# Kernel optimization log

Measured on AMD Instinct MI355X. Metric: run time of the kernel, lower is better.

The kernel has to match this reference:

```python
"""One inference step of a 1-layer hybrid streaming encoder (chunk-causal, CHUNK=64 frames).

Layer: adaLN-modulated RMSNorm -> parallel token mixers on the same normalised input
(A: HGRN2 gated linear recurrence with state expansion; B: chunked attention over own chunk
+ 8 previous chunks with a learned clipped relative-position bias), each branch projected to
D_MODEL, merged by per-channel sigmoid gates from the input, one output projection, gated residual;
then adaLN-modulated RMSNorm -> SwiGLU FFN, gated residual. Final RMSNorm.

Inputs:
  x_prompt (BATCH, SEQ, D_MODEL), x_sample (DEC_BATCH, DEC_SEQ, D_MODEL)
  c_prompt (BATCH, D_MODEL), c_sample (DEC_BATCH, D_MODEL)
  state_hgrn (DEPTH, DEC_BATCH, H_A, DK_A, DV_A)            recurrent matrix state of mixer A
  cache_k, cache_v (DEPTH, DEC_BATCH, min(WINDOW, PAST_LEN), H_B, DH_B)  newest rows of mixer B
  weights (leading DEPTH axis), norm_final (D_MODEL,)
Returns the tuple
  (y_prompt (BATCH, SEQ, D_MODEL),
   y_sample (DEC_BATCH, DEC_SEQ, D_MODEL),
   state_hgrn_prompt (DEPTH, BATCH, H_A, DK_A, DV_A),
   cache_k_prompt, cache_v_prompt (DEPTH, BATCH, min(WINDOW, SEQ), H_B, DH_B),
   state_hgrn_sample (DEPTH, DEC_BATCH, H_A, DK_A, DV_A),
   cache_k_sample, cache_v_sample (DEPTH, DEC_BATCH, DEC_SEQ, H_B, DH_B))
"""
import jax, jax.numpy as jnp
from jax import lax
import numpy as np

D_MODEL = 1024
BATCH = 2
SEQ = 16384
DEPTH = 1
DEC_BATCH = 32
DEC_SEQ = 64
PAST_LEN = 2048

CHUNK = 64
H_A = 4
DK_A = 128
DV_A = 128
K_A = H_A * DK_A
V_A = H_A * DV_A
H_B = 8
DH_B = 64
W_B = H_B * DH_B
N_PAST_CHUNKS = 8
WINDOW = N_PAST_CHUNKS * CHUNK
REL_CLIP = 128
NUM_REL = CHUNK + REL_CLIP
D_FF = -(-8 * D_MODEL // (3 * 256)) * 256
SPLIT_SIZES = [K_A, K_A, V_A, V_A, W_B, W_B, W_B, D_MODEL, D_MODEL]
IN_COLS = int(sum(SPLIT_SIZES))
EPS = 1e-6
NEG = -1e30


def rmsnorm(x, g):
    xf = x.astype(jnp.float32)
    y = xf * lax.rsqrt(jnp.mean(xf * xf, axis=-1, keepdims=True) + EPS) * g.astype(jnp.float32)
    return y.astype(x.dtype)


def hgrn2_recurrence(q, logf, k, v, s0):
    b, l = q.shape[:2]
    c = CHUNK if l % CHUNK == 0 else l
    n = l // c

    def to_chunks(t):
        return t.reshape(b, n, c, *t.shape[2:]).swapaxes(0, 1)

    tri = jnp.tril(jnp.ones((c, c), dtype=bool))

    def step(s, inp):
        qc, lfc, kc, vc = inp
        cum = jnp.cumsum(lfc, axis=1)
        tot = cum[:, -1]
        ref = cum[:, c // 2][:, None]
        a = jnp.einsum('bthk,bshk->bhts', qc * jnp.exp(cum - ref), kc * jnp.exp(ref - cum))
        a = jnp.where(tri, a, 0.0)
        o = (jnp.einsum('bhts,bshv->bthv', a, vc)
             + jnp.einsum('bthk,bhkv->bthv', qc * jnp.exp(cum), s))
        s_new = (jnp.exp(tot)[..., None] * s
                 + jnp.einsum('bshk,bshv->bhkv', kc * jnp.exp(tot[:, None] - cum), vc))
        return s_new, o

    s_fin, o = lax.scan(step, s0, (to_chunks(q), to_chunks(logf), to_chunks(k), to_chunks(v)))
    o = o.swapaxes(0, 1).reshape(b, l, *o.shape[3:])
    return o, s_fin


def band_attention(q, k, v, q_pos, k_pos, rel_bias):
    s = jnp.einsum('bqhd,bkhd->bhqk', q, k).astype(jnp.float32) * (DH_B ** -0.5)
    dist = q_pos[:, None] - k_pos[None, :]
    bias = rel_bias.astype(jnp.float32)[:, jnp.clip(dist, -(CHUNK - 1), REL_CLIP) + (CHUNK - 1)]
    qc = (q_pos // CHUNK)[:, None]
    kc = (k_pos // CHUNK)[None, :]
    mask = (k_pos[None, :] >= 0) & (kc <= qc) & (qc - kc <= N_PAST_CHUNKS)
    s = jnp.where(mask[None, None], s + bias[None], NEG)
    p = jax.nn.softmax(s, axis=-1).astype(v.dtype)
    return jnp.einsum('bhqk,bkhd->bqhd', p, v)


def prompt_band_attention(q, k, v, rel_bias):
    b, l, h, d = q.shape
    n = l // CHUNK
    pad = ((0, 0), (WINDOW, 0), (0, 0), (0, 0))
    kp = jnp.pad(k, pad)
    vp = jnp.pad(v, pad)

    def one_chunk(i):
        start = i * CHUNK
        qc = lax.dynamic_slice_in_dim(q, start, CHUNK, axis=1)
        kc = lax.dynamic_slice_in_dim(kp, start, WINDOW + CHUNK, axis=1)
        vc = lax.dynamic_slice_in_dim(vp, start, WINDOW + CHUNK, axis=1)
        q_pos = start + jnp.arange(CHUNK, dtype=jnp.int32)
        k_pos = start - WINDOW + jnp.arange(WINDOW + CHUNK, dtype=jnp.int32)
        return band_attention(qc, kc, vc, q_pos, k_pos, rel_bias)

    o = lax.map(one_chunk, jnp.arange(n, dtype=jnp.int32))
    return o.swapaxes(0, 1).reshape(b, l, h, d)


def mixer(h, lb, w_in, hgrn_out_norm, w_branch_a, rel_bias, w_branch_b, w_out, s0, kv_cache):
    b, l, _ = h.shape
    p = h @ w_in
    qa, fa, ia, ga, qb, kb, vb, gate_a, gate_b = jnp.split(
        p, list(np.cumsum(SPLIT_SIZES)[:-1]), axis=-1)
    f = lb + (1.0 - lb) * jax.nn.sigmoid(fa.astype(jnp.float32))
    logf = jnp.log(f).reshape(b, l, H_A, DK_A)
    k_a = (1.0 - f).reshape(b, l, H_A, DK_A)
    q_a = jax.nn.silu(qa.astype(jnp.float32)).reshape(b, l, H_A, DK_A)
    v_a = ia.astype(jnp.float32).reshape(b, l, H_A, DV_A)
    o_a, s_fin = hgrn2_recurrence(q_a, logf, k_a, v_a, s0.astype(jnp.float32))
    o_a = o_a * lax.rsqrt(jnp.mean(o_a * o_a, axis=-1, keepdims=True) + EPS)
    o_a = (o_a.reshape(b, l, V_A) * hgrn_out_norm.astype(jnp.float32)).astype(h.dtype)
    y_a = (o_a * jax.nn.silu(ga)) @ w_branch_a
    q_b = qb.reshape(b, l, H_B, DH_B)
    k_b = kb.reshape(b, l, H_B, DH_B)
    v_b = vb.reshape(b, l, H_B, DH_B)
    if kv_cache is None:
        o_b = prompt_band_attention(q_b, k_b, v_b, rel_bias)
        keep = min(WINDOW, l)
        k_rows, v_rows = k_b[:, l - keep:], v_b[:, l - keep:]
    else:
        ck, cv = kv_cache
        w = ck.shape[1]
        q_pos = PAST_LEN + jnp.arange(l, dtype=jnp.int32)
        k_pos = jnp.concatenate([PAST_LEN - w + jnp.arange(w, dtype=jnp.int32), q_pos])
        o_b = band_attention(q_b, jnp.concatenate([ck, k_b], axis=1),
                             jnp.concatenate([cv, v_b], axis=1), q_pos, k_pos, rel_bias)
        k_rows, v_rows = k_b, v_b
    y_b = o_b.reshape(b, l, W_B) @ w_branch_b
    y = (jax.nn.sigmoid(gate_a) * y_a + jax.nn.sigmoid(gate_b) * y_b) @ w_out
    return y, s_fin.astype(h.dtype), k_rows, v_rows


def trunk(x, c, states, caches_k, caches_v, w_ada, b_ada, norm_mix, w_in, hgrn_lb_logits,
          hgrn_out_norm, w_branch_a, rel_bias, w_branch_b, w_out, norm_ffn, w_ffn_in,
          w_ffn_out, norm_final):
    b = x.shape[0]
    lb_all = jnp.cumsum(jax.nn.softmax(hgrn_lb_logits.astype(jnp.float32), axis=0), axis=0)
    new_s, new_k, new_v = [], [], []
    for layer in range(DEPTH):
        mod = jax.nn.silu(c) @ w_ada[layer] + b_ada[layer]
        sh1, sc1, g1, sh2, sc2, g2 = jnp.split(mod[:, None, :], 6, axis=-1)
        h = rmsnorm(x, norm_mix[layer]) * (1.0 + sc1) + sh1
        if states is None:
            s0 = jnp.zeros((b, H_A, DK_A, DV_A), jnp.float32)
            kv = None
        else:
            s0 = states[layer]
            kv = (caches_k[layer], caches_v[layer])
        y, s_fin, k_rows, v_rows = mixer(h, lb_all[layer], w_in[layer], hgrn_out_norm[layer],
                                         w_branch_a[layer], rel_bias[layer], w_branch_b[layer],
                                         w_out[layer], s0, kv)
        x = x + g1 * y
        h = rmsnorm(x, norm_ffn[layer]) * (1.0 + sc2) + sh2
        a, u = jnp.split(h @ w_ffn_in[layer], 2, axis=-1)
        x = x + g2 * ((jax.nn.silu(a) * u) @ w_ffn_out[layer])
        new_s.append(s_fin)
        new_k.append(k_rows)
        new_v.append(v_rows)
    return rmsnorm(x, norm_final), jnp.stack(new_s), jnp.stack(new_k), jnp.stack(new_v)


def setup_inputs(seed: int = 0) -> dict:
    key = jax.random.key(seed)
    ks = jax.random.split(key, 24)
    f32 = jnp.float32

    def nrm(k, shape, scale=1.0):
        return jax.random.normal(k, shape, f32) * scale

    cache_rows = min(WINDOW, PAST_LEN)
    return {
        'x_prompt': nrm(ks[0], (BATCH, SEQ, D_MODEL)),
        'x_sample': nrm(ks[1], (DEC_BATCH, DEC_SEQ, D_MODEL)),
        'c_prompt': nrm(ks[2], (BATCH, D_MODEL)),
        'c_sample': nrm(ks[3], (DEC_BATCH, D_MODEL)),
        'state_hgrn': nrm(ks[4], (DEPTH, DEC_BATCH, H_A, DK_A, DV_A), 0.5),
        'cache_k': nrm(ks[5], (DEPTH, DEC_BATCH, cache_rows, H_B, DH_B)),
        'cache_v': nrm(ks[6], (DEPTH, DEC_BATCH, cache_rows, H_B, DH_B)),
        'w_ada': nrm(ks[7], (DEPTH, D_MODEL, 6 * D_MODEL), 0.5 * D_MODEL ** -0.5),
        'b_ada': nrm(ks[8], (DEPTH, 6 * D_MODEL), 0.02),
        'norm_mix': 1.0 + nrm(ks[9], (DEPTH, D_MODEL), 0.05),
        'w_in': nrm(ks[10], (DEPTH, D_MODEL, IN_COLS), D_MODEL ** -0.5),
        'hgrn_lb_logits': nrm(ks[11], (DEPTH + 1, K_A), 0.1),
        'hgrn_out_norm': 1.0 + nrm(ks[12], (DEPTH, V_A), 0.05),
        'w_branch_a': nrm(ks[13], (DEPTH, V_A, D_MODEL), V_A ** -0.5),
        'rel_bias': nrm(ks[14], (DEPTH, H_B, NUM_REL), 0.5),
        'w_branch_b': nrm(ks[15], (DEPTH, W_B, D_MODEL), W_B ** -0.5),
        'w_out': nrm(ks[16], (DEPTH, D_MODEL, D_MODEL), D_MODEL ** -0.5),
        'norm_ffn': 1.0 + nrm(ks[17], (DEPTH, D_MODEL), 0.05),
        'w_ffn_in': nrm(ks[18], (DEPTH, D_MODEL, 2 * D_FF), D_MODEL ** -0.5),
        'w_ffn_out': nrm(ks[19], (DEPTH, D_FF, D_MODEL), D_FF ** -0.5),
        'norm_final': 1.0 + nrm(ks[20], (D_MODEL,), 0.05),
    }


def reference(x_prompt, x_sample, c_prompt, c_sample, state_hgrn, cache_k, cache_v, w_ada, b_ada,
              norm_mix, w_in, hgrn_lb_logits, hgrn_out_norm, w_branch_a, rel_bias, w_branch_b,
              w_out, norm_ffn, w_ffn_in, w_ffn_out, norm_final):
    y_prompt, s_p, k_p, v_p = trunk(x_prompt, c_prompt, None, None, None, w_ada, b_ada, norm_mix,
                                    w_in, hgrn_lb_logits, hgrn_out_norm, w_branch_a, rel_bias,
                                    w_branch_b, w_out, norm_ffn, w_ffn_in, w_ffn_out, norm_final)
    y_sample, s_s, k_s, v_s = trunk(x_sample, c_sample, state_hgrn, cache_k, cache_v, w_ada, b_ada,
                                    norm_mix, w_in, hgrn_lb_logits, hgrn_out_norm, w_branch_a,
                                    rel_bias, w_branch_b, w_out, norm_ffn, w_ffn_in, w_ffn_out,
                                    norm_final)
    return (y_prompt, y_sample, s_p, k_p, v_p, s_s, k_s, v_s)
```

## Files before the change

kernel.hip:

```cpp
#include <hip/hip_runtime.h>
#include <hip/hip_cooperative_groups.h>
#include <cstdio>
#include <cstdint>
namespace cg = cooperative_groups;
#ifndef PROBE_DUP
#define PROBE_DUP 0
#endif

#define DI __device__ __forceinline__
#define LAS __attribute__((address_space(3)))
typedef unsigned short bf16_t;
typedef short bf16x8 __attribute__((ext_vector_type(8)));
typedef float f32x4 __attribute__((ext_vector_type(4)));
typedef float f32x2 __attribute__((ext_vector_type(2)));
typedef float f32x16 __attribute__((ext_vector_type(16)));
typedef unsigned u32x4 __attribute__((ext_vector_type(4)));
typedef unsigned u32x2 __attribute__((ext_vector_type(2)));
typedef __bf16 bf2_t __attribute__((ext_vector_type(2)));

constexpr int D = 1024, TP = 32768, TS = 2048, T = TP + TS, NCH = T / 64, NBATCH = 34;
constexpr int INC = 5632, FF = 2816;
constexpr float EPS = 1e-6f, LOG2E = 1.4426950408889634f;
constexpr size_t OFF_Y = 0, OFF_SP = (size_t)T * D, OFF_KP = OFF_SP + 131072, OFF_VP = OFF_KP + 524288, OFF_SS = OFF_VP + 524288,
                 OFF_KS = OFF_SS + 2097152, OFF_VS = OFF_KS + 1048576, OUT_TOTAL = OFF_VS + 1048576;
constexpr size_t MiB = 1u << 20;
constexpr size_t WS_MOD = 1 * MiB, WS_DEC = 2 * MiB, WS_SC = 4 * MiB, WS_WADA = 5 * MiB, WS_WIN = 17 * MiB, WS_WAB = 28 * MiB, WS_WO = 30 * MiB,
                 WS_WFI = 32 * MiB, WS_WFO = 43 * MiB, WS_H = 50 * MiB, WS_QOB = 118 * MiB, WS_KA = 186 * MiB, WS_VA = 220 * MiB, WS_GA = 254 * MiB,
                 WS_KB = 288 * MiB, WS_VB = 322 * MiB, WS_CUM = 356 * MiB, WS_SST = 424 * MiB, WS_END = 492 * MiB;
constexpr size_t WS_U = WS_H, WS_M = WS_KA, WS_HID = WS_KA, WS_X1B = WS_QOB, WS_X2B = WS_H;
constexpr size_t WS_BAR = 0, BAR_BYTES = 16384;
constexpr int LDS_BYTES = 140 * 1024, LDS_ST_OFF = 136 * 1024;

struct Params {
    const float *x_prompt, *x_sample, *c_prompt, *c_sample, *state, *cache_k, *cache_v, *w_ada, *b_ada, *norm_mix, *w_in, *lb_logits, *out_norm,
                *w_a, *rel_bias, *w_b, *w_out, *norm_ffn, *w_ffn_in, *w_ffn_out, *norm_final;
    float* out; unsigned char* ws;
};

DI int fresh_tid() { int t = threadIdx.x; asm volatile("" : "+v"(t)); return t; }
DI int launder(int v) { asm volatile("" : "+v"(v)); return v; }
DI unsigned pk2(float a, float b) { f32x2 v = {a, b}; bf2_t r = __builtin_convertvector(v, bf2_t); return __builtin_bit_cast(unsigned, r); }
DI float bflo(unsigned u) { return __uint_as_float(u << 16); }
DI float bfhi(unsigned u) { return __uint_as_float(u & 0xffff0000u); }
DI float bf2f(short s) { return __uint_as_float(((unsigned)(unsigned short)s) << 16); }
DI float sigm(float x) { return __builtin_amdgcn_rcpf(1.f + __expf(-x)); }
DI float silu(float x) { return x * sigm(x); }
DI int batch_of(int r) { return r < TP ? (r >> 14) : 2 + ((r - TP) >> 6); }
DI int crow(int reg, int h) { return (reg & 3) + 8 * (reg >> 2) + 4 * h; }
DI bf16x8 pack8(const f32x16& x, int s) {
    u32x4 p; p.x = pk2(x[8 * s], x[8 * s + 1]); p.y = pk2(x[8 * s + 2], x[8 * s + 3]); p.z = pk2(x[8 * s + 4], x[8 * s + 5]); p.w = pk2(x[8 * s + 6], x[8 * s + 7]);
    return __builtin_bit_cast(bf16x8, p);
}
DI bf16x8 pack8f(const float* v) { u32x4 p; p.x = pk2(v[0], v[1]); p.y = pk2(v[2], v[3]); p.z = pk2(v[4], v[5]); p.w = pk2(v[6], v[7]); return __builtin_bit_cast(bf16x8, p); }
DI bf16x8 ident_frag(int ks, int l31, int hf) {
    const int jj = l31 - 16 * ks - 8 * hf; bf16x8 r;
#pragma unroll
    for (int j = 0; j < 8; ++j) r[j] = (j == jj) ? (short)0x3F80 : (short)0;
    return r;
}
#define MFMA32(a, b, c) __builtin_amdgcn_mfma_f32_32x32x16_bf16((a), (b), (c), 0, 0, 0)
DI f32x16 zero16() { f32x16 z;
#pragma unroll
    for (int i = 0; i < 16; ++i) z[i] = 0.f; return z; }

namespace pg8 {
constexpr int BM = 256, BK = 64, HALF = 128, HTB = HALF * BK * 2, STAGE_BYTES = 8 * HTB, NXCD = 8, WGM = 8;
__host__ __device__ __forceinline__ int lds_byte(int r, int c) { const int st = (r >> 4) * 2 + (c >> 5), rr = r & 15, cc = c & 31, ob = rr * 64 + cc * 2; return st * 1024 + (ob ^ (((ob >> 9) & 1) << 5)); }
__host__ __device__ __forceinline__ void stage_rc(int b, int& R, int& C) { const int st = b / 1024, sb = b % 1024, swz = sb ^ (((sb >> 9) & 1) << 5); R = (st >> 1) * 16 + swz / 64; C = (st & 1) * 32 + (swz % 64) / 2; }
__host__ __device__ __forceinline__ int perm32(int rho) { const int n = rho >> 4, i = rho & 15; return 8 * (i >> 2) + 4 * n + (i & 3); }
struct Unit { int pm, pn; };
struct Gemm { const bf16_t* A; const bf16_t* Bt; int M, N, K; };
struct StaticOrder {
    int nM, nN, nwg, G, c;
    __device__ void init(int M, int N, int G_, int c_) { nM = M / BM; nN = N / BM; nwg = nM * nN; G = G_; c = c_; }
    __device__ bool next(int i, Unit& u) const {
        const long L = (long)i * G + c; if (L >= nwg) return false;
        int wgid = (int)L; { const int q = nwg / NXCD, r = nwg % NXCD, xcd = wgid % NXCD, off = wgid / NXCD; wgid = (xcd < r ? xcd * (q + 1) : r * (q + 1) + (xcd - r) * q) + off; }
        const int nig = WGM * nN, gid = wgid / nig, fm = gid * WGM, gsz = (nM - fm) < WGM ? (nM - fm) : WGM;
        u.pm = fm + ((wgid % nig) % gsz); u.pn = (wgid % nig) / gsz; return true;
    }
};
template <class Epi, class Sched, bool ALIGN_EPI = false, bool SP2 = false>
__device__ __forceinline__ void gemm_phase(LAS unsigned char* lds, const Gemm g, const Sched& S, const Epi& E) {
    const int tid = fresh_tid(), wid = __builtin_amdgcn_readfirstlane(tid >> 6), lane = tid & 63, wr = wid >> 2, wc = wid & 3, fr = lane & 15, fq = lane >> 4;
    const int K = g.K, nt = K / BK;
    unsigned voffA[2], voffB[2];
#pragma unroll
    for (int i = 0; i < 2; ++i) { int R, C; stage_rc(tid * 16 + i * 8192, R, C); const int Rb = Epi::PERM ? ((R & ~31) + perm32(R & 31)) : R;
        voffA[i] = (unsigned)(R * K + C) * 2u; voffB[i] = (unsigned)(Rb * K + C) * 2u; }
    const size_t kstep = (size_t)(BK * 2);
    const size_t hstep = (size_t)HALF * K * 2;
    const size_t tstep = 2 * hstep;
    const unsigned ldsw = (unsigned)wid * 1024u;
    const int aoff = lds_byte(wr * 64 + fr, fq * 8), boff = lds_byte(wc * 32 + fr, fq * 8);
#define PG8_SA(b, h) (((b) * 2 + (h)) * HTB)
#define PG8_SB(b, h) ((4 + (b) * 2 + (h)) * HTB)
#define PG8_STAGE(bufoff, gbase, voff) do { _Pragma("unroll") for (int _i = 0; _i < 2; ++_i) \
        __builtin_amdgcn_global_load_lds((const unsigned*)((const char*)(gbase) + (voff)[_i]), (LAS unsigned*)(lds + (bufoff) + ldsw + _i * 8192), 16, 0, 0); } while (0)
#define PG8_LDA(dst, b, h) do { _Pragma("unroll") for (int m = 0; m < 4; ++m) _Pragma("unroll") for (int k = 0; k < 2; ++k) dst[m][k] = *(const LAS bf16x8*)(lds + PG8_SA(b, h) + aoff + m * 2048 + k * 1024); } while (0)
#define PG8_LDB(dst, b, h) do { _Pragma("unroll") for (int n = 0; n < 2; ++n) _Pragma("unroll") for (int k = 0; k < 2; ++k) dst[n][k] = *(const LAS bf16x8*)(lds + PG8_SB(b, h) + boff + n * 2048 + k * 1024); } while (0)
#define PG8_MMA(ai, bj, At, Bt) do { __builtin_amdgcn_s_setprio(1); _Pragma("unroll") for (int m = 0; m < 4; ++m) _Pragma("unroll") for (int n = 0; n < 2; ++n) _Pragma("unroll") for (int k = 0; k < 2; ++k) \
        acc[ai][bj][m][n] = __builtin_amdgcn_mfma_f32_16x16x32_bf16(Bt[n][k], At[m][k], acc[ai][bj][m][n], 0, 0, 0); __builtin_amdgcn_s_setprio(0); } while (0)
#define PG8_WAIT_V(n) asm volatile("s_waitcnt vmcnt(" #n ")" ::: "memory")
#define PG8_WAIT_L(n) asm volatile("s_waitcnt lgkmcnt(" #n ")" ::: "memory")
#define PG8_BAR __builtin_amdgcn_s_barrier()
#define PG8_SCHED __builtin_amdgcn_sched_barrier(0)
    Unit cur, nxt; int ui = 0;
    if (!S.next(0, cur)) return;
    f32x4 acc[2][2][4][2];
#pragma unroll
    for (int a = 0; a < 2; ++a)
#pragma unroll
        for (int b = 0; b < 2; ++b)
#pragma unroll
            for (int m = 0; m < 4; ++m)
#pragma unroll
                for (int n = 0; n < 2; ++n) acc[a][b][m][n] = (f32x4){0.f, 0.f, 0.f, 0.f};
    bf16x8 At[4][2], B0[2][2], B1[2][2];
    const char* cA = (const char*)g.A + (size_t)cur.pm * tstep; const char* cB = (const char*)g.Bt + (size_t)cur.pn * tstep;
    if constexpr (SP2) {
        PG8_STAGE(PG8_SB(0, 0), cB, voffB); PG8_STAGE(PG8_SB(0, 1), cB + hstep, voffB); PG8_STAGE(PG8_SA(0, 0), cA, voffA); PG8_STAGE(PG8_SA(0, 1), cA + hstep, voffA);
        if (wr == 1) PG8_BAR;
        PG8_WAIT_V(2); PG8_BAR;
        PG8_STAGE(PG8_SB(1, 0), cB + kstep, voffB); PG8_STAGE(PG8_SA(1, 0), cA + kstep, voffA); PG8_STAGE(PG8_SB(1, 1), cB + hstep + kstep, voffB);
        PG8_WAIT_V(6); PG8_BAR;
    } else {
        PG8_STAGE(PG8_SB(0, 0), cB, voffB); PG8_STAGE(PG8_SA(0, 0), cA, voffA); PG8_STAGE(PG8_SB(0, 1), cB + hstep, voffB); PG8_STAGE(PG8_SA(0, 1), cA + hstep, voffA);
        if (wr == 1) PG8_BAR;
        PG8_WAIT_V(4); PG8_BAR;
        PG8_STAGE(PG8_SB(1, 0), cB + kstep, voffB); PG8_STAGE(PG8_SA(1, 0), cA + kstep, voffA); PG8_STAGE(PG8_SB(1, 1), cB + hstep + kstep, voffB);
        PG8_WAIT_V(6); PG8_BAR;
    }
// ... 47 lines not shown
                    for (int n = 0; n < 2; ++n) acc[a][b][m][n] = (f32x4){0.f, 0.f, 0.f, 0.f};
        cur = nxt; cA = nA; cB = nB; ++ui;
        if constexpr (ALIGN_EPI) { if (wr == 1) PG8_BAR; }
    }
    PG8_WAIT_V(0);
    if constexpr (!ALIGN_EPI) { if (wr == 0) PG8_BAR; }
    PG8_BAR;
#undef PG8_SA
#undef PG8_SB
#undef PG8_STAGE
#undef PG8_LDA
#undef PG8_LDB
#undef PG8_MMA
#undef PG8_WAIT_V
#undef PG8_WAIT_L
#undef PG8_BAR
#undef PG8_SCHED
}
}
using pg8::Unit;
typedef f32x4 Acc[2][2][4][2];

DI u32x4 pack_row8(const f32x4& v0, const f32x4& v1) { u32x4 w; w.x = pk2(v0[0], v0[1]); w.y = pk2(v0[2], v0[3]); w.z = pk2(v1[0], v1[1]); w.w = pk2(v1[2], v1[3]); return w; }

struct EpiMod {
    static constexpr bool PERM = false, MIDK = false;
    float* mod; const float* bias;
    DI void operator()(Acc& acc, const Unit& u, int wr, int wc, int fr, int fq) const {
        { const int t_ = fresh_tid(); fr = t_ & 15; fq = (t_ >> 4) & 3; }
        if (u.pm != 0 || wr != 0) return;
#pragma unroll
        for (int m = 0; m < 3; ++m) { const int r = 16 * m + fr; if (r < NBATCH) {
#pragma unroll
            for (int bj = 0; bj < 2; ++bj)
#pragma unroll
                for (int n = 0; n < 2; ++n) { const int col = u.pn * 256 + bj * 128 + wc * 32 + n * 16 + 4 * fq;
                    *(f32x4*)(mod + (size_t)r * 6144 + col) = acc[0][bj][m][n] + *(const f32x4*)(bias + col); } } }
    }
};

struct EpiIn {
    static constexpr bool PERM = true, MIDK = false;
    bf16_t *QOB, *KA, *VA, *GA, *KB, *VB, *SGA, *SGB; float *CUM, *DEC; const float* lbl; float* out;
    DI void operator()(Acc& acc, const Unit& u, int wr, int wc, int fr, int fq) const {
        { const int t_ = fresh_tid(); fr = t_ & 15; fq = (t_ >> 4) & 3; }
        const int pn = u.pn, rt = wr * 64 + fr, row0 = u.pm * 256 + rt, cw = wc * 32 + 8 * fq, lane = fq * 16 + fr;
        if (pn >= 14) {
            const size_t o0 = (size_t)row0 * 1024 + (pn - 14) * 128 + cw;
#pragma unroll
            for (int ai = 0; ai < 2; ++ai)
#pragma unroll
                for (int m = 0; m < 4; ++m) { f32x4 r0, r1, b0, b1;
#pragma unroll
                    for (int j = 0; j < 4; ++j) { b0[j] = sigm(acc[ai][1][m][0][j]); b1[j] = sigm(acc[ai][1][m][1][j]);
                        r0[j] = sigm(acc[ai][0][m][0][j]) * __builtin_amdgcn_rcpf(b0[j]); r1[j] = sigm(acc[ai][0][m][1][j]) * __builtin_amdgcn_rcpf(b1[j]); }
                    const size_t o = o0 + (size_t)(ai * 128 + m * 16) * 1024;
                    *(u32x4*)(SGA + o) = pack_row8(r0, r1); *(u32x4*)(SGB + o) = pack_row8(b0, b1); __builtin_amdgcn_sched_barrier(0); }
            return;
        }
        const int seg = pn >> 1, col0 = (pn & 1) * 256 + cw;
        if (seg == 1) {
#pragma unroll
            for (int bj = 0; bj < 2; ++bj) {
                float lb[2][4];
#pragma unroll
                for (int n = 0; n < 2; ++n)
#pragma unroll
                    for (int j = 0; j < 4; ++j) { const int c = col0 + bj * 128 + 4 * n + j; lb[n][j] = __builtin_amdgcn_rcpf(1.f + __expf(lbl[512 + c] - lbl[c])); }
#pragma unroll
                for (int ai = 0; ai < 2; ++ai) {
                    const size_t rbase = (size_t)(u.pm * 256 + ai * 128 + wr * 64 + launder(fr)) * 512 + col0 + bj * 128;
#pragma unroll
                    for (int m = 0; m < 4; ++m) { f32x4 k0, k1;
#pragma unroll
                        for (int j = 0; j < 4; ++j) {
                            float f = lb[0][j] + (1.f - lb[0][j]) * sigm(acc[ai][bj][m][0][j]); k0[j] = 1.f - f; acc[ai][bj][m][0][j] = __logf(f);
                            f = lb[1][j] + (1.f - lb[1][j]) * sigm(acc[ai][bj][m][1][j]); k1[j] = 1.f - f; acc[ai][bj][m][1][j] = __logf(f); }
                        *(u32x4*)(KA + rbase + (size_t)m * 16 * 512) = pack_row8(k0, k1); }
                    __builtin_amdgcn_sched_barrier(0);
#pragma unroll
                    for (int n = 0; n < 2; ++n)
#pragma unroll
                        for (int j = 0; j < 4; ++j) { float carry = 0.f;
#pragma unroll
                            for (int m = 0; m < 4; ++m) { float v = acc[ai][bj][m][n][j];
                                v += __int_as_float(__builtin_amdgcn_update_dpp(0, __float_as_int(v), 0x111, 0xf, 0xf, false));
                                v += __int_as_float(__builtin_amdgcn_update_dpp(0, __float_as_int(v), 0x112, 0xf, 0xf, false));
                                v += __int_as_float(__builtin_amdgcn_update_dpp(0, __float_as_int(v), 0x114, 0xf, 0xf, false));
                                v += __int_as_float(__builtin_amdgcn_update_dpp(0, __float_as_int(v), 0x118, 0xf, 0xf, false));
                                v += carry; carry = __shfl(v, lane | 15); acc[ai][bj][m][n][j] = v; } }
                    __builtin_amdgcn_sched_barrier(0);
#pragma unroll
                    for (int m = 0; m < 4; ++m) { float* cp = CUM + rbase + (size_t)m * 16 * 512; *(f32x4*)cp = acc[ai][bj][m][0]; *(f32x4*)(cp + 4) = acc[ai][bj][m][1]; }
                    if (fr == 15) {
#pragma unroll
                        for (int n = 0; n < 2; ++n) { f32x4 e;
#pragma unroll
                            for (int j = 0; j < 4; ++j) e[j] = __expf(acc[ai][bj][3][n][j]);
                            *(f32x4*)(DEC + (size_t)(u.pm * 4 + ai * 2 + wr) * 512 + col0 + bj * 128 + 4 * n) = e; } }
                    __builtin_amdgcn_sched_barrier(0);
                }
            }
            return;
        }
        bf16_t* dst; int pitch = 512; float* o32 = nullptr;
        switch (seg) {
            case 0: dst = QOB + col0; pitch = 1024; break;
// ... 125 lines not shown
    const int c = lane & 7;
#pragma unroll
    for (int j = 0; j < 4; ++j) { const int n = (lane >> 3) + 8 * j; const LAS float* s = scr + (8 * c) * 33 + n;
        u32x4 o; o.x = pk2(s[0 * 33], s[1 * 33]); o.y = pk2(s[2 * 33], s[3 * 33]); o.z = pk2(s[4 * 33], s[5 * 33]); o.w = pk2(s[6 * 33], s[7 * 33]);
        *(u32x4*)(WT + (size_t)(drow0 + n) * pitch + koff + k0 + 8 * c) = o; }
    asm volatile("s_waitcnt lgkmcnt(0)" ::: "memory");
}
DI void phase_prep(const Params& p, LAS unsigned char* lds) {
    const int tid = fresh_tid(), lane = tid & 63, wave = __builtin_amdgcn_readfirstlane(tid >> 6);
    LAS float* scr = (LAS float*)(lds + wave * 16384);
    const int gw = blockIdx.x * 8 + wave, NGW = gridDim.x * 8;
    unsigned char* ws = p.ws;
    constexpr int I_ADA = 16 * 192, I_IN = 16 * 176, I_A = 8 * 32, I_O = 16 * 32, I_FI = 16 * 176, I_FO = 44 * 32;
    constexpr int NIT = I_ADA + I_IN + 2 * I_A + I_O + I_FI + I_FO;
    for (int it = gw; it < NIT; it += NGW) {
        int r = it;
        if (r < I_ADA) { const int kb = r / 192, nb = r % 192; transpose_item(p.w_ada, 6144, (bf16_t*)(ws + WS_WADA), 1024, 0, 64 * kb, 32 * nb, 32 * nb, scr, lane); continue; } r -= I_ADA;
        if (r < I_IN) { const int kb = r / 176, nb = r % 176, n0 = 32 * nb; int dr = n0;
            if (n0 >= 3584) { const int j = n0 < 4608 ? n0 - 3584 : n0 - 4608; dr = 3584 + 256 * (j >> 7) + (j & 127) + (n0 < 4608 ? 0 : 128); }
            transpose_item(p.w_in, INC, (bf16_t*)(ws + WS_WIN), 1024, 0, 64 * kb, n0, dr, scr, lane); continue; } r -= I_IN;
        if (r < I_A) { const int kb = r / 32, nb = r % 32; transpose_item(p.w_a, 1024, (bf16_t*)(ws + WS_WAB), 1024, 0, 64 * kb, 32 * nb, 32 * nb, scr, lane); continue; } r -= I_A;
        if (r < I_A) { const int kb = r / 32, nb = r % 32; transpose_item(p.w_b, 1024, (bf16_t*)(ws + WS_WAB), 1024, 512, 64 * kb, 32 * nb, 32 * nb, scr, lane); continue; } r -= I_A;
        if (r < I_O) { const int kb = r / 32, nb = r % 32; transpose_item(p.w_out, 1024, (bf16_t*)(ws + WS_WO), 1024, 0, 64 * kb, 32 * nb, 32 * nb, scr, lane); continue; } r -= I_O;
        if (r < I_FI) { const int kb = r / 176, nb = r % 176; const int n0 = 32 * nb; const int j0 = n0 < FF ? n0 : n0 - FF;
            transpose_item(p.w_ffn_in, INC, (bf16_t*)(ws + WS_WFI), 1024, 0, 64 * kb, n0, 256 * (j0 >> 7) + (j0 & 127) + (n0 < FF ? 0 : 128), scr, lane); continue; } r -= I_FI;
        { const int kb = r / 32, nb = r % 32; transpose_item(p.w_ffn_out, 1024, (bf16_t*)(ws + WS_WFO), FF, 0, 64 * kb, 32 * nb, 32 * nb, scr, lane); }
    }
    bf16_t* SC = (bf16_t*)(ws + WS_SC);
    for (int i = blockIdx.x * 512 + tid; i < 256 * 1024 / 2; i += gridDim.x * 512) { const int row = (2 * i) >> 10, col = (2 * i) & 1023; float a = 0.f, b = 0.f;
        if (row < NBATCH) { const float* c = row < 2 ? p.c_prompt + row * D : p.c_sample + (row - 2) * D; a = silu(c[col]); b = silu(c[col + 1]); }
        ((unsigned*)SC)[i] = pk2(a, b); }
}

DI float wave_sum(float v) {
#pragma unroll
    for (int o = 1; o < 64; o <<= 1) v += __shfl_xor(v, o);
    return v;
}
DI void phase_norm_mod(const float* xp, const float* xs, const float* nw, const float* mod, int sh_off, int sc_off, bf16_t* H) {
    const int tid = fresh_tid(), lane = tid & 63, wave = __builtin_amdgcn_readfirstlane(tid >> 6);
    const int gw = blockIdx.x * 8 + wave, NGW = gridDim.x * 8;
    for (int r = gw; r < T; r += NGW) {
        const float* xr = r < TP ? xp + (size_t)r * D : xs + (size_t)(r - TP) * D; const float* mb = mod + (size_t)batch_of(r) * 6144;
        f32x4 v[4]; float s = 0.f;
#pragma unroll
        for (int j = 0; j < 4; ++j) { v[j] = *(const f32x4*)(xr + 4 * lane + 256 * j); s += (v[j][0] * v[j][0] + v[j][1] * v[j][1]) + (v[j][2] * v[j][2] + v[j][3] * v[j][3]); }
        const float rstd = __builtin_amdgcn_rsqf(wave_sum(s) * (1.f / D) + EPS);
#pragma unroll
        for (int j = 0; j < 4; ++j) { const int col = 4 * lane + 256 * j; const f32x4 w = *(const f32x4*)(nw + col), sc = *(const f32x4*)(mb + sc_off + col), sh = *(const f32x4*)(mb + sh_off + col);
            const f32x4 h = v[j] * rstd * w * (sc + 1.f) + sh; u32x2 o; o.x = pk2(h[0], h[1]); o.y = pk2(h[2], h[3]);
            *(u32x2*)(H + (size_t)r * D + col) = o; }
    }
}
DI void phase_norm_mod_b(const bf16_t* xb, const float* nw, const float* mod, int sh_off, int sc_off, bf16_t* H) {
    const int tid = fresh_tid(), lane = tid & 63, wave = __builtin_amdgcn_readfirstlane(tid >> 6);
    const int gw = blockIdx.x * 8 + wave, NGW = gridDim.x * 8;
    for (int r = gw; r < T; r += NGW) {
        const bf16_t* xr = xb + (size_t)r * D; const float* mb = mod + (size_t)batch_of(r) * 6144;
        float v[2][8]; float s = 0.f;
#pragma unroll
        for (int j = 0; j < 2; ++j) { const u32x4 x = *(const u32x4*)(xr + 8 * lane + 512 * j);
#pragma unroll
            for (int i = 0; i < 4; ++i) { v[j][2 * i] = bflo(x[i]); v[j][2 * i + 1] = bfhi(x[i]); s += v[j][2 * i] * v[j][2 * i] + v[j][2 * i + 1] * v[j][2 * i + 1]; } }
        const float rstd = __builtin_amdgcn_rsqf(wave_sum(s) * (1.f / D) + EPS);
#pragma unroll
        for (int j = 0; j < 2; ++j) { const int col = 8 * lane + 512 * j; f32x4 h[2];
#pragma unroll
            for (int q = 0; q < 2; ++q) { const f32x4 w = *(const f32x4*)(nw + col + 4 * q), sc = *(const f32x4*)(mb + sc_off + col + 4 * q), sh = *(const f32x4*)(mb + sh_off + col + 4 * q);
                const f32x4 x = {v[j][4 * q], v[j][4 * q + 1], v[j][4 * q + 2], v[j][4 * q + 3]}; h[q] = x * rstd * w * (sc + 1.f) + sh; }
            *(u32x4*)(H + (size_t)r * D + col) = pack_row8(h[0], h[1]); }
    }
}
DI void phase_final_norm(const bf16_t* xb, float* y, const float* nw) {
    const int tid = fresh_tid(), lane = tid & 63, wave = __builtin_amdgcn_readfirstlane(tid >> 6);
    const int gw = blockIdx.x * 8 + wave, NGW = gridDim.x * 8;
    for (int r = gw; r < T; r += NGW) { const bf16_t* xr = xb + (size_t)r * D; float* yr = y + (size_t)r * D;
        float v[2][8]; float s = 0.f;
#pragma unroll
        for (int j = 0; j < 2; ++j) { const u32x4 x = *(const u32x4*)(xr + 8 * lane + 512 * j);
#pragma unroll
            for (int i = 0; i < 4; ++i) { v[j][2 * i] = bflo(x[i]); v[j][2 * i + 1] = bfhi(x[i]); s += v[j][2 * i] * v[j][2 * i] + v[j][2 * i + 1] * v[j][2 * i + 1]; } }
        const float rstd = __builtin_amdgcn_rsqf(wave_sum(s) * (1.f / D) + EPS);
#pragma unroll
        for (int j = 0; j < 2; ++j) { const int col = 8 * lane + 512 * j;
#pragma unroll
            for (int q = 0; q < 2; ++q) { const f32x4 x = {v[j][4 * q], v[j][4 * q + 1], v[j][4 * q + 2], v[j][4 * q + 3]}; *(f32x4*)(yr + col + 4 * q) = x * rstd * *(const f32x4*)(nw + col + 4 * q); } }
    }
}

DI void hgrn_u_item(const Params& p, int item, int lane) {
    const int c = item >> 5, rem = item & 31, h = rem >> 3, kt = (rem >> 1) & 3, vh = rem & 1, l31 = lane & 31, hf = lane >> 5;
    const float* CUM = (const float*)(p.ws + WS_CUM); const bf16_t* KA = (const bf16_t*)(p.ws + WS_KA); const bf16_t* VA = (const bf16_t*)(p.ws + WS_VA); bf16_t* U = (bf16_t*)(p.ws + WS_U);
    const int kcol = h * 128 + 32 * kt + l31;
    const float tot = CUM[(size_t)(c * 64 + 63) * 512 + kcol];
    bf16x8 kdf[2][2];
#pragma unroll
    for (int st = 0; st < 2; ++st) { f32x16 kd;
#pragma unroll
        for (int r = 0; r < 16; ++r) { const size_t idx = (size_t)(c * 64 + 32 * st + crow(r, hf)) * 512 + kcol; kd[r] = bf2f((short)KA[idx]) * __expf(tot - CUM[idx]); }
        kdf[st][0] = pack8(kd, 0); kdf[st][1] = pack8(kd, 1); }
    const bf16x8 id0 = ident_frag(0, l31, hf), id1 = ident_frag(1, l31, hf);
#pragma unroll
    for (int vtl = 0; vtl < 2; ++vtl) { const int vt = 2 * vh + vtl; f32x16 dacc = zero16();
#pragma unroll
        for (int st = 0; st < 2; ++st) { const bf16_t* vp = VA + (size_t)(c * 64 + 32 * st + l31) * 512 + h * 128 + 32 * vt + 8 * hf;
            f32x16 vx = zero16(); vx = MFMA32(*(const bf16x8*)vp, id0, vx); vx = MFMA32(*(const bf16x8*)(vp + 16), id1, vx);
            dacc = MFMA32(kdf[st][0], pack8(vx, 0), dacc); dacc = MFMA32(kdf[st][1], pack8(vx, 1), dacc); }
        bf16_t* up = U + ((size_t)(c * 4 + h) * 128 + 32 * vt + l31) * 128 + 32 * kt + 4 * hf;
#pragma unroll
        for (int g = 0; g < 4; ++g) { u32x2 o; o.x = pk2(dacc[4 * g], dacc[4 * g + 1]); o.y = pk2(dacc[4 * g + 2], dacc[4 * g + 3]); *(u32x2*)(up + 8 * g) = o; }
    }
}

DI void scan_prompt_item(const Params& p, int item, int lane) {
    const int bh = item >> 5, vq = item & 31, b = bh >> 2, h = bh & 3, kg = lane & 31, vv = lane >> 5;
    const float* __restrict__ DEC = (const float*)(p.ws + WS_DEC); const bf16_t* __restrict__ U = (const bf16_t*)(p.ws + WS_U); bf16_t* __restrict__ SST = (bf16_t*)(p.ws + WS_SST);
    f32x4 S0 = {0.f, 0.f, 0.f, 0.f}, S1 = {0.f, 0.f, 0.f, 0.f};
    const int v0 = 4 * vq + vv, v1 = v0 + 2;
#pragma unroll 16
    for (int n = 0; n < 256; ++n) { const int c = b * 256 + n;
        const f32x4 d = *(const f32x4*)(DEC + (size_t)c * 512 + h * 128 + 4 * kg);
        const size_t o0 = ((size_t)(c * 4 + h) * 128 + v0) * 128 + 4 * kg, o1 = ((size_t)(c * 4 + h) * 128 + v1) * 128 + 4 * kg;
        const u32x2 u0 = *(const u32x2*)(U + o0), u1 = *(const u32x2*)(U + o1);
        u32x2 s; s.x = pk2(S0[0], S0[1]); s.y = pk2(S0[2], S0[3]); *(u32x2*)(SST + o0) = s;
        s.x = pk2(S1[0], S1[1]); s.y = pk2(S1[2], S1[3]); *(u32x2*)(SST + o1) = s;
        S0[0] = d[0] * S0[0] + bflo(u0.x); S0[1] = d[1] * S0[1] + bfhi(u0.x); S0[2] = d[2] * S0[2] + bflo(u0.y); S0[3] = d[3] * S0[3] + bfhi(u0.y);
        S1[0] = d[0] * S1[0] + bflo(u1.x); S1[1] = d[1] * S1[1] + bfhi(u1.x); S1[2] = d[2] * S1[2] + bflo(u1.y); S1[3] = d[3] * S1[3] + bfhi(u1.y);
    }
    float* sp = p.out + OFF_SP + ((size_t)bh * 128 + 4 * kg) * 128;
// ... 223 lines not shown
#endif
#if PROBE_DUP == 10
    GRID_BAR(); GRID_BAR(); GRID_BAR(); GRID_BAR(); GRID_BAR(); GRID_BAR(); GRID_BAR(); GRID_BAR(); GRID_BAR(); GRID_BAR();
#endif
    GRID_BAR();
    { pg8::Gemm g{H, (const bf16_t*)(ws + WS_WIN), T, INC, 1024}; pg8::StaticOrder S; S.init(T, INC, G, bx);
      EpiIn E{(bf16_t*)(ws + WS_QOB), (bf16_t*)(ws + WS_KA), (bf16_t*)(ws + WS_VA), (bf16_t*)(ws + WS_GA), (bf16_t*)(ws + WS_KB), (bf16_t*)(ws + WS_VB),
              (bf16_t*)(p.out), (bf16_t*)(p.out) + (size_t)T * 1024, (float*)(ws + WS_CUM), (float*)(ws + WS_DEC), p.lb_logits, p.out};
      pg8::gemm_phase<EpiIn, pg8::StaticOrder, true, true>(lds, g, S, E);
#if PROBE_DUP == 2
      GRID_BAR(); pg8::gemm_phase<EpiIn, pg8::StaticOrder, true, true>(lds, g, S, E);
#endif
    }
    GRID_BAR();
    { const int tid = fresh_tid(), lane = tid & 63, wave = __builtin_amdgcn_readfirstlane(tid >> 6);
      for (int it = wave * G + bx; it < NCH * 32; it += 8 * G) hgrn_u_item(p, it, lane);
#if PROBE_DUP == 3
      for (int it = wave * G + bx; it < NCH * 32; it += 8 * G) hgrn_u_item(p, it, lane);
#endif
    }
    GRID_BAR();
    {
        const int tid = fresh_tid(), lane = tid & 63, wave = __builtin_amdgcn_readfirstlane(tid >> 6);
        LAS float* biasl = (LAS float*)lds;
        for (int i = tid; i < 8 * 192; i += 512) biasl[i] = p.rel_bias[i] * LOG2E;
        __syncthreads();
#if PROBE_DUP == 4
        if (wave != 0) { const int gw = (wave - 1) * G + bx, NGW = 7 * G; for (int it = gw; it < NCH * 16; it += NGW) attn_item(p, it, lane, biasl, (bf16_t*)(ws + WS_SST), 512); }
        GRID_BAR();
#endif
#if PROBE_DUP == 41
        if (wave == 0) { for (int it = bx; it < 256; it += G) scan_prompt_item(p, it, lane); }
        GRID_BAR();
#endif
        if (wave == 0) { for (int it = bx; it < 256; it += G) scan_prompt_item(p, it, lane); }
        else {
            const int gw = (wave - 1) * G + bx, NGW = 7 * G;
            for (int it = gw; it < 4096; it += NGW) scan_sample_item(p, it, lane);
            for (int it = gw; it < NCH * 16; it += NGW) attn_item(p, it, lane, biasl);
        }
    }
    GRID_BAR();
    { const int tid = fresh_tid(), lane = tid & 63, wave = __builtin_amdgcn_readfirstlane(tid >> 6);
#if PROBE_DUP == 5
      for (int it = wave * G + bx; it < NCH * 8; it += 8 * G) hgrn_out_item(p, it, lane, (bf16_t*)(ws + WS_U));
      GRID_BAR();
#endif
      for (int it = wave * G + bx; it < NCH * 8; it += 8 * G) hgrn_out_item(p, it, lane); }
    GRID_BAR();
    { pg8::Gemm g{(const bf16_t*)(ws + WS_QOB), (const bf16_t*)(ws + WS_WAB), T, 1024, 1024}; pg8::StaticOrder S; S.init(T, 1024, G, bx);
      EpiMerge E{(const bf16_t*)(p.out), (const bf16_t*)(p.out) + (size_t)T * 1024, (bf16_t*)(ws + WS_M)};
      pg8::gemm_phase<EpiMerge, pg8::StaticOrder, true, true>(lds, g, S, E); }
    GRID_BAR();
    { pg8::Gemm g{(const bf16_t*)(ws + WS_M), (const bf16_t*)(ws + WS_WO), T, 1024, 1024}; pg8::StaticOrder S; S.init(T, 1024, G, bx);
      EpiRes<false> E{p.x_prompt, p.x_sample, nullptr, (bf16_t*)(ws + WS_X1B), MOD + 2048}; pg8::gemm_phase<EpiRes<false>, pg8::StaticOrder, true, true>(lds, g, S, E);
#if PROBE_DUP == 7
      GRID_BAR(); pg8::gemm_phase<EpiRes<false>, pg8::StaticOrder, true, true>(lds, g, S, E);
#endif
    }
    GRID_BAR();
    phase_norm_mod_b((const bf16_t*)(ws + WS_X1B), p.norm_ffn, MOD, 3072, 4096, H);
    GRID_BAR();
    { pg8::Gemm g{H, (const bf16_t*)(ws + WS_WFI), T, INC, 1024}; pg8::StaticOrder S; S.init(T, INC, G, bx);
      EpiFfnIn E{(bf16_t*)(ws + WS_HID)}; pg8::gemm_phase<EpiFfnIn, pg8::StaticOrder, true, true>(lds, g, S, E);
#if PROBE_DUP == 9
      GRID_BAR(); pg8::gemm_phase<EpiFfnIn, pg8::StaticOrder, true, true>(lds, g, S, E);
#endif
    }
    GRID_BAR();
    { pg8::Gemm g{(const bf16_t*)(ws + WS_HID), (const bf16_t*)(ws + WS_WFO), T, 1024, FF}; pg8::StaticOrder S; S.init(T, 1024, G, bx);
      EpiRes<true> E{nullptr, nullptr, (const bf16_t*)(ws + WS_X1B), (bf16_t*)(ws + WS_X2B), MOD + 5120}; pg8::gemm_phase<EpiRes<true>, pg8::StaticOrder, true, true>(lds, g, S, E); }
    GRID_BAR();
    phase_final_norm((const bf16_t*)(ws + WS_X2B), p.out, p.norm_final);
}

extern "C" void kernel_launch(void* const* d_in, const int* in_sizes, int n_in, void* d_out, int out_size, void* d_ws, size_t ws_size, hipStream_t stream) {
    static int grid = 0;
    if (grid == 0) {
        if (n_in != 21 || (size_t)out_size != OUT_TOTAL || ws_size < WS_END) { fprintf(stderr, "kernel_launch: unexpected sizes n_in %d out %d ws %zu\n", n_in, out_size, ws_size); grid = -1; return; }
        int dev = 0, cus = 0, per = 0;
        (void)hipGetDevice(&dev); (void)hipDeviceGetAttribute(&cus, hipDeviceAttributeMultiprocessorCount, dev);
        (void)hipFuncSetAttribute((const void*)fwd_megakernel, hipFuncAttributeMaxDynamicSharedMemorySize, LDS_BYTES);
        (void)hipOccupancyMaxActiveBlocksPerMultiprocessor(&per, (const void*)fwd_megakernel, 512, LDS_BYTES);
        if (per < 1) per = 1;
        grid = cus * per; fprintf(stderr, "kernel_launch: grid %d (cus %d x %d)\n", grid, cus, per);
    }
    if (grid < 0) return;
    if (hipMemsetAsync((char*)d_ws + WS_BAR, 0, BAR_BYTES, stream) != hipSuccess) { fprintf(stderr, "kernel_launch: memset failed\n"); return; }
    Params p{};
    const float** f = (const float**)&p;
    for (int i = 0; i < 21; ++i) f[i] = (const float*)d_in[i];
    p.out = (float*)d_out; p.ws = (unsigned char*)d_ws;
    void* args[] = {&p};
    hipError_t e = hipLaunchCooperativeKernel((const void*)fwd_megakernel, dim3(grid), dim3(512), args, LDS_BYTES, stream);
    if (e != hipSuccess) fprintf(stderr, "cooperative launch failed: %s (grid %d)\n", hipGetErrorString(e), grid);
}
```

Baseline: 1.893 ms.

## Overlap sample-row GEMM tail with prompt-row norm phases across block subsets

Splits the output-projection and FFN-out GEMMs into a prompt-row pass over all blocks and a sample-row pass handled by 32 blocks. Meanwhile the remaining blocks run the following row-norm phase on the already finished prompt rows, and the sample-row norm runs after an extra barrier. The aim is to fill the GEMM wave-quantization tail with independent norm work, at the cost of extra grid barriers and a smaller grid for the sample rows. It also clamps a sigmoid gate before taking its reciprocal, which guards against a divide-by-zero.

```diff
diff --git a/kernel.hip b/kernel.hip
--- a/kernel.hip
+++ b/kernel.hip
@@ -71,13 +71,13 @@
 struct Unit { int pm, pn; };
 struct Gemm { const bf16_t* A; const bf16_t* Bt; int M, N, K; };
 struct StaticOrder {
-    int nM, nN, nwg, G, c;
-    __device__ void init(int M, int N, int G_, int c_) { nM = M / BM; nN = N / BM; nwg = nM * nN; G = G_; c = c_; }
+    int nM, nN, nwg, G, c, pm_off;
+    __device__ void init(int M, int N, int G_, int c_, int pm_off_ = 0) { nM = M / BM; nN = N / BM; nwg = nM * nN; G = G_; c = c_; pm_off = pm_off_; }
     __device__ bool next(int i, Unit& u) const {
         const long L = (long)i * G + c; if (L >= nwg) return false;
         int wgid = (int)L; { const int q = nwg / NXCD, r = nwg % NXCD, xcd = wgid % NXCD, off = wgid / NXCD; wgid = (xcd < r ? xcd * (q + 1) : r * (q + 1) + (xcd - r) * q) + off; }
         const int nig = WGM * nN, gid = wgid / nig, fm = gid * WGM, gsz = (nM - fm) < WGM ? (nM - fm) : WGM;
-        u.pm = fm + ((wgid % nig) % gsz); u.pn = (wgid % nig) / gsz; return true;
+        u.pm = pm_off + fm + ((wgid % nig) % gsz); u.pn = (wgid % nig) / gsz; return true;
     }
 };
 template <class Epi, class Sched, bool ALIGN_EPI = false, bool SP2 = false>
@@ -231,7 +231,7 @@
 #pragma unroll
                 for (int m = 0; m < 4; ++m) { f32x4 r0, r1, b0, b1;
 #pragma unroll
-                    for (int j = 0; j < 4; ++j) { b0[j] = sigm(acc[ai][1][m][0][j]); b1[j] = sigm(acc[ai][1][m][1][j]);
+                    for (int j = 0; j < 4; ++j) { b0[j] = fmaxf(sigm(acc[ai][1][m][0][j]), 1e-30f); b1[j] = fmaxf(sigm(acc[ai][1][m][1][j]), 1e-30f);
                         r0[j] = sigm(acc[ai][0][m][0][j]) * __builtin_amdgcn_rcpf(b0[j]); r1[j] = sigm(acc[ai][0][m][1][j]) * __builtin_amdgcn_rcpf(b1[j]); }
                     const size_t o = o0 + (size_t)(ai * 128 + m * 16) * 1024;
                     *(u32x4*)(SGA + o) = pack_row8(r0, r1); *(u32x4*)(SGB + o) = pack_row8(b0, b1); __builtin_amdgcn_sched_barrier(0); }
@@ -463,10 +463,10 @@
             *(u32x2*)(H + (size_t)r * D + col) = o; }
     }
 }
-DI void phase_norm_mod_b(const bf16_t* xb, const float* nw, const float* mod, int sh_off, int sc_off, bf16_t* H) {
+DI void phase_norm_mod_b(const bf16_t* xb, const float* nw, const float* mod, int sh_off, int sc_off, bf16_t* H, int r_lo = 0, int r_hi = T, int b_lo = 0) {
     const int tid = fresh_tid(), lane = tid & 63, wave = __builtin_amdgcn_readfirstlane(tid >> 6);
-    const int gw = blockIdx.x * 8 + wave, NGW = gridDim.x * 8;
-    for (int r = gw; r < T; r += NGW) {
+    const int gw = ((int)blockIdx.x - b_lo) * 8 + wave, NGW = ((int)gridDim.x - b_lo) * 8;
+    for (int r = r_lo + gw; r < r_hi; r += NGW) {
         const bf16_t* xr = xb + (size_t)r * D; const float* mb = mod + (size_t)batch_of(r) * 6144;
         float v[2][8]; float s = 0.f;
 #pragma unroll
@@ -482,10 +482,10 @@
             *(u32x4*)(H + (size_t)r * D + col) = pack_row8(h[0], h[1]); }
     }
 }
-DI void phase_final_norm(const bf16_t* xb, float* y, const float* nw) {
+DI void phase_final_norm(const bf16_t* xb, float* y, const float* nw, int r_lo = 0, int r_hi = T, int b_lo = 0) {
     const int tid = fresh_tid(), lane = tid & 63, wave = __builtin_amdgcn_readfirstlane(tid >> 6);
-    const int gw = blockIdx.x * 8 + wave, NGW = gridDim.x * 8;
-    for (int r = gw; r < T; r += NGW) { const bf16_t* xr = xb + (size_t)r * D; float* yr = y + (size_t)r * D;
+    const int gw = ((int)blockIdx.x - b_lo) * 8 + wave, NGW = ((int)gridDim.x - b_lo) * 8;
+    for (int r = r_lo + gw; r < r_hi; r += NGW) { const bf16_t* xr = xb + (size_t)r * D; float* yr = y + (size_t)r * D;
         float v[2][8]; float s = 0.f;
 #pragma unroll
         for (int j = 0; j < 2; ++j) { const u32x4 x = *(const u32x4*)(xr + 8 * lane + 512 * j);
@@ -815,14 +815,20 @@
       EpiMerge E{(const bf16_t*)(p.out), (const bf16_t*)(p.out) + (size_t)T * 1024, (bf16_t*)(ws + WS_M)};
       pg8::gemm_phase<EpiMerge, pg8::StaticOrder, true, true>(lds, g, S, E); }
     GRID_BAR();
-    { pg8::Gemm g{(const bf16_t*)(ws + WS_M), (const bf16_t*)(ws + WS_WO), T, 1024, 1024}; pg8::StaticOrder S; S.init(T, 1024, G, bx);
-      EpiRes<false> E{p.x_prompt, p.x_sample, nullptr, (bf16_t*)(ws + WS_X1B), MOD + 2048}; pg8::gemm_phase<EpiRes<false>, pg8::StaticOrder, true, true>(lds, g, S, E);
-#if PROBE_DUP == 7
-      GRID_BAR(); pg8::gemm_phase<EpiRes<false>, pg8::StaticOrder, true, true>(lds, g, S, E);
-#endif
-    }
-    GRID_BAR();
-    phase_norm_mod_b((const bf16_t*)(ws + WS_X1B), p.norm_ffn, MOD, 3072, 4096, H);
+    const bool split_ps = G >= 64;
+    { pg8::Gemm g{(const bf16_t*)(ws + WS_M), (const bf16_t*)(ws + WS_WO), T, 1024, 1024}; EpiRes<false> E{p.x_prompt, p.x_sample, nullptr, (bf16_t*)(ws + WS_X1B), MOD + 2048};
+      if (split_ps) {
+        { pg8::StaticOrder S; S.init(TP, 1024, G, bx); pg8::gemm_phase<EpiRes<false>, pg8::StaticOrder, true, true>(lds, g, S, E); }
+        GRID_BAR();
+        if (bx < 32) { pg8::StaticOrder S; S.init(TS, 1024, 32, bx, TP / 256); pg8::gemm_phase<EpiRes<false>, pg8::StaticOrder, true, true>(lds, g, S, E); }
+        else phase_norm_mod_b((const bf16_t*)(ws + WS_X1B), p.norm_ffn, MOD, 3072, 4096, H, 0, TP, 32);
+        GRID_BAR();
+        phase_norm_mod_b((const bf16_t*)(ws + WS_X1B), p.norm_ffn, MOD, 3072, 4096, H, TP, T, 0);
+      } else {
+        pg8::StaticOrder S; S.init(T, 1024, G, bx); pg8::gemm_phase<EpiRes<false>, pg8::StaticOrder, true, true>(lds, g, S, E);
+        GRID_BAR();
+        phase_norm_mod_b((const bf16_t*)(ws + WS_X1B), p.norm_ffn, MOD, 3072, 4096, H);
+      } }
     GRID_BAR();
     { pg8::Gemm g{H, (const bf16_t*)(ws + WS_WFI), T, INC, 1024}; pg8::StaticOrder S; S.init(T, INC, G, bx);
       EpiFfnIn E{(bf16_t*)(ws + WS_HID)}; pg8::gemm_phase<EpiFfnIn, pg8::StaticOrder, true, true>(lds, g, S, E);
@@ -831,10 +837,19 @@
 #endif
     }
     GRID_BAR();
-    { pg8::Gemm g{(const bf16_t*)(ws + WS_HID), (const bf16_t*)(ws + WS_WFO), T, 1024, FF}; pg8::StaticOrder S; S.init(T, 1024, G, bx);
-      EpiRes<true> E{nullptr, nullptr, (const bf16_t*)(ws + WS_X1B), (bf16_t*)(ws + WS_X2B), MOD + 5120}; pg8::gemm_phase<EpiRes<true>, pg8::StaticOrder, true, true>(lds, g, S, E); }
-    GRID_BAR();
-    phase_final_norm((const bf16_t*)(ws + WS_X2B), p.out, p.norm_final);
+    { pg8::Gemm g{(const bf16_t*)(ws + WS_HID), (const bf16_t*)(ws + WS_WFO), T, 1024, FF}; EpiRes<true> E{nullptr, nullptr, (const bf16_t*)(ws + WS_X1B), (bf16_t*)(ws + WS_X2B), MOD + 5120};
+      if (split_ps) {
+        { pg8::StaticOrder S; S.init(TP, 1024, G, bx); pg8::gemm_phase<EpiRes<true>, pg8::StaticOrder, true, true>(lds, g, S, E); }
+        GRID_BAR();
+        if (bx < 32) { pg8::StaticOrder S; S.init(TS, 1024, 32, bx, TP / 256); pg8::gemm_phase<EpiRes<true>, pg8::StaticOrder, true, true>(lds, g, S, E); }
+        else phase_final_norm((const bf16_t*)(ws + WS_X2B), p.out, p.norm_final, 0, TP, 32);
+        GRID_BAR();
+        phase_final_norm((const bf16_t*)(ws + WS_X2B), p.out, p.norm_final, TP, T, 0);
+      } else {
+        pg8::StaticOrder S; S.init(T, 1024, G, bx); pg8::gemm_phase<EpiRes<true>, pg8::StaticOrder, true, true>(lds, g, S, E);
+        GRID_BAR();
+        phase_final_norm((const bf16_t*)(ws + WS_X2B), p.out, p.norm_final);
+      } }
 }
 
 extern "C" void kernel_launch(void* const* d_in, const int* in_sizes, int n_in, void* d_out, int out_size, void* d_ws, size_t ws_size, hipStream_t stream) {
```

Result: no change. 1.870 ms (-1.2%).
